# Kernel optimization log

Hardware: AMD Instinct MI355X
Metric: run time of the kernel (lower is better)

Reference implementation:

```python
import math
import jax, jax.numpy as jnp
from jax import lax

D_MODEL = 1024
BATCH = 8
SEQ = 8192
DEPTH = 2

GRID_W = 64
MEM_TOKENS = 256
HEAD_DIM = 64
D_MIX = D_MODEL
NA_DIM = D_MIX // 4
NA_HEADS = NA_DIM // HEAD_DIM
NA_WIN_ROWS = 8
NA_WIN_COLS = 16
SSD_DIM = D_MIX // 2
SSD_HEADS = SSD_DIM // HEAD_DIM
SSD_GROUPS = 2
SSD_STATE = 64
SSD_CONV = 5
SSD_CHUNK = 128
SSD_CONV_DIM = SSD_DIM + 2 * SSD_GROUPS * SSD_STATE
S5_DIM = D_MIX - NA_DIM - SSD_DIM
S5_GROUP_CH = 16
S5_GROUPS = S5_DIM // S5_GROUP_CH
S5_STATE = 64
XA_HEADS = 4
XA_HEAD_DIM = D_MODEL // XA_HEADS
D_FF = 4 * D_MODEL
IN_SIZES = (NA_DIM, NA_DIM, NA_DIM, SSD_DIM, SSD_CONV_DIM, 2 * SSD_HEADS, S5_DIM)
D_IN_PROJ = sum(IN_SIZES)
LN_EPS = 1e-5
NEG_BIG = -1e30
DEEPNORM_ALPHA = (2 * DEPTH) ** 0.25
DEEPNORM_BETA = (8 * DEPTH) ** -0.25


def _split_cols(t, sizes):
    offs, acc = [], 0
    for s in sizes[:-1]:
        acc += s
        offs.append(acc)
    return jnp.split(t, offs, axis=-1)


def layernorm(x, g, b):
    xf = x.astype(jnp.float32)
    mu = jnp.mean(xf, axis=-1, keepdims=True)
    var = jnp.mean(jnp.square(xf - mu), axis=-1, keepdims=True)
    y = (xf - mu) * lax.rsqrt(var + LN_EPS) * g.astype(jnp.float32) + b.astype(jnp.float32)
    return y.astype(x.dtype)


def neighbourhood_attention(q, k, v, rpb):
    bsz, t, nh, dh = q.shape
    rows = t // GRID_W
    wr = min(NA_WIN_ROWS, rows)
    q = q.reshape(bsz, rows, GRID_W, nh, dh)
    k = k.reshape(bsz, rows, GRID_W, nh, dh)
    v = v.reshape(bsz, rows, GRID_W, nh, dh)
    r = jnp.arange(rows)
    r0 = jnp.clip(r - wr // 2, 0, rows - wr)
    row_idx = r0[:, None] + jnp.arange(wr)[None, :]
    kg = jnp.take(k, row_idx, axis=1)
    vg = jnp.take(v, row_idx, axis=1)
    c = jnp.arange(GRID_W)
    c0 = jnp.clip(c - NA_WIN_COLS // 2, 0, GRID_W - NA_WIN_COLS)
    col_mask = (c[None, :] >= c0[:, None]) & (c[None, :] < c0[:, None] + NA_WIN_COLS)
    ri = row_idx - r[:, None] + (NA_WIN_ROWS - 1)
    ci = jnp.clip(c[None, :] - c[:, None], -(NA_WIN_COLS - 1), NA_WIN_COLS - 1) + (NA_WIN_COLS - 1)
    bias = rpb.astype(jnp.float32)[:, ri[:, None, :, None], ci[None, :, None, :]]
    s = jnp.einsum('brqhd,brjkhd->bhrqjk', q, kg).astype(jnp.float32) * (dh ** -0.5) + bias
    s = jnp.where(col_mask[:, None, :], s, NEG_BIG)
    p = jax.nn.softmax(s.reshape(bsz, nh, rows, GRID_W, wr * GRID_W), axis=-1)
    p = p.reshape(bsz, nh, rows, GRID_W, wr, GRID_W).astype(v.dtype)
    o = jnp.einsum('bhrqjk,brjkhd->brqhd', p, vg)
    return o.reshape(bsz, t, nh * dh)


def ssd_scan(x, dt, a, bm, cm):
    bsz, t, nh, hp = x.shape
    nc = t // SSD_CHUNK
    qc = SSD_CHUNK
    rep = nh // SSD_GROUPS
    xdt = (x * dt[..., None]).reshape(bsz, nc, qc, nh, hp)
    bg = bm.reshape(bsz, nc, qc, SSD_GROUPS, SSD_STATE)
    cg = cm.reshape(bsz, nc, qc, SSD_GROUPS, SSD_STATE)
    acs = jnp.cumsum((dt * a).reshape(bsz, nc, qc, nh), axis=2)
    acs_h = acs.transpose(0, 3, 1, 2)
    seg = acs_h[..., :, None] - acs_h[..., None, :]
    tril = jnp.tril(jnp.ones((qc, qc), dtype=bool))
    decay_ls = jnp.exp(jnp.where(tril, seg, -jnp.inf))
    cb = jnp.repeat(jnp.einsum('bclgn,bcsgn->bgcls', cg, bg), rep, axis=1)
    y_diag = jnp.einsum('bhcls,bcshp->bclhp', cb * decay_ls, xdt)
    bh = jnp.repeat(bg, rep, axis=3)
    ch = jnp.repeat(cg, rep, axis=3)
    decay_to_end = jnp.exp(acs[:, :, -1:, :] - acs)
    states = jnp.einsum('bcshn,bcshp->bchpn', bh * decay_to_end[..., None], xdt)
    chunk_decay = jnp.exp(acs[:, :, -1, :])

    def step(h, inp):
        s_c, d_c = inp
        return h * d_c[:, :, None, None] + s_c, h

    h0 = jnp.zeros((bsz, nh, hp, SSD_STATE), jnp.float32)
    _, prev = lax.scan(step, h0, (states.transpose(1, 0, 2, 3, 4), chunk_decay.transpose(1, 0, 2)))
    prev = prev.transpose(1, 0, 2, 3, 4)
    y_off = jnp.einsum('bclhn,bchpn->bclhp', ch * jnp.exp(acs)[..., None], prev)
    return (y_diag + y_off).reshape(bsz, t, nh, hp)


def ssd_mixer(z, xbc, dt_raw, conv_w, conv_b, dt_bias, a_log, d_skip, norm_w):
    bsz, t, _ = z.shape
    xbc = lax.conv_general_dilated(
        xbc, conv_w[:, None, :].astype(xbc.dtype), window_strides=(1,),
        padding=[(SSD_CONV // 2, SSD_CONV // 2)], dimension_numbers=('NWC', 'WIO', 'NWC'),
        feature_group_count=SSD_CONV_DIM)
    xbc = jax.nn.silu((xbc + conv_b).astype(jnp.float32))
    xs, bm, cm = jnp.split(xbc, [SSD_DIM, SSD_DIM + SSD_GROUPS * SSD_STATE], axis=-1)
    xs = xs.reshape(bsz, t, SSD_HEADS, HEAD_DIM)
    bm = bm.reshape(bsz, t, SSD_GROUPS, SSD_STATE)
    cm = cm.reshape(bsz, t, SSD_GROUPS, SSD_STATE)
    dt = jax.nn.softplus(dt_raw.astype(jnp.float32).reshape(bsz, t, 2, SSD_HEADS) + dt_bias.astype(jnp.float32))
    a = -jnp.exp(a_log.astype(jnp.float32))
    flip = lambda u: jnp.flip(u, axis=1)
    y_fwd = ssd_scan(xs, dt[:, :, 0], a[0], bm, cm)
    y_bwd = flip(ssd_scan(flip(xs), flip(dt[:, :, 1]), a[1], flip(bm), flip(cm)))
    y = y_fwd + y_bwd + d_skip.astype(jnp.float32)[:, None] * xs
    y = y.reshape(bsz, t, SSD_DIM) * jax.nn.silu(z.astype(jnp.float32))
    y = y * lax.rsqrt(jnp.mean(jnp.square(y), axis=-1, keepdims=True) + LN_EPS) * norm_w.astype(jnp.float32)
    return y.astype(z.dtype)


def _cmul_scan_op(e1, e2):
    a1r, a1i, b1r, b1i = e1
    a2r, a2i, b2r, b2i = e2
    return (a2r * a1r - a2i * a1i,
            a2r * a1i + a2i * a1r,
            a2r * b1r - a2i * b1i + b2r,
            a2r * b1i + a2i * b1r + b2i)


def s5_mixer(u, lam_re, lam_im, log_dt, b_re, b_im, c_re, c_im, d_skip, glu_w, glu_b):
    bsz, t, _ = u.shape
    uf = u.astype(jnp.float32)
    ug = uf.reshape(bsz, t, S5_GROUPS, S5_GROUP_CH).transpose(1, 0, 2, 3)
    y = d_skip.astype(jnp.float32) * uf
    for direction in range(2):
        dt = jnp.exp(log_dt[direction].astype(jnp.float32))[:, None]
        lr = lam_re[direction].astype(jnp.float32)
        li = lam_im[direction].astype(jnp.float32)
        mag = jnp.exp(lr * dt)
        ar, ai = mag * jnp.cos(li * dt), mag * jnp.sin(li * dt)
        den = lr * lr + li * li
        fr = ((ar - 1.0) * lr + ai * li) / den
        fi = (ai * lr - (ar - 1.0) * li) / den
        br, bi = b_re[direction].astype(jnp.float32), b_im[direction].astype(jnp.float32)
        bbr = fr[..., None] * br - fi[..., None] * bi
        bbi = fr[..., None] * bi + fi[..., None] * br
        bu_re = jnp.einsum('gph,tbgh->tbgp', bbr, ug)
        bu_im = jnp.einsum('gph,tbgh->tbgp', bbi, ug)
        a_re = jnp.broadcast_to(ar, (t, 1, S5_GROUPS, S5_STATE))
        a_im = jnp.broadcast_to(ai, (t, 1, S5_GROUPS, S5_STATE))
        _, _, xr, xi = lax.associative_scan(_cmul_scan_op, (a_re, a_im, bu_re, bu_im),
                                            axis=0, reverse=(direction == 1))
        yd = (jnp.einsum('ghp,tbgp->btgh', c_re[direction].astype(jnp.float32), xr)
              - jnp.einsum('ghp,tbgp->btgh', c_im[direction].astype(jnp.float32), xi))
        y = y + yd.reshape(bsz, t, S5_DIM)
    g = jax.nn.gelu(y)
    out = g * jax.nn.sigmoid(g @ glu_w.astype(jnp.float32) + glu_b.astype(jnp.float32))
    return out.astype(u.dtype)


def hybrid_mixer(h, w_in, rpb, conv_w, conv_b, dt_bias, a_log, d_ssd, ssd_norm_w,
                 lam_re, lam_im, log_dt, b_re, b_im, c_re, c_im, d_s5, glu_w, glu_b, w_out):
    bsz, t, _ = h.shape
    proj = h @ w_in
    q, k, v, z, xbc, dt_raw, u = _split_cols(proj, IN_SIZES)
    heads = lambda a: a.reshape(bsz, t, NA_HEADS, HEAD_DIM)
    o_na = neighbourhood_attention(heads(q), heads(k), heads(v), rpb).astype(h.dtype)
    o_ssd = ssd_mixer(z, xbc, dt_raw, conv_w, conv_b, dt_bias, a_log, d_ssd, ssd_norm_w)
    o_s5 = s5_mixer(u, lam_re, lam_im, log_dt, b_re, b_im, c_re, c_im, d_s5, glu_w, glu_b)
    mixed = jnp.concatenate([o_na, o_ssd, o_s5], axis=-1)
    return mixed @ w_out


def cross_attention(h, mem, wq, wk, wv, wo):
    bsz, t, _ = h.shape
    m = mem.shape[1]
    q = (h @ wq).reshape(bsz, t, XA_HEADS, XA_HEAD_DIM)
    k = (mem @ wk).reshape(bsz, m, XA_HEADS, XA_HEAD_DIM)
    v = (mem @ wv).reshape(bsz, m, XA_HEADS, XA_HEAD_DIM)
    s = jnp.einsum('bthd,bmhd->bhtm', q, k).astype(jnp.float32) * (XA_HEAD_DIM ** -0.5)
    p = jax.nn.softmax(s, axis=-1).astype(v.dtype)
    o = jnp.einsum('bhtm,bmhd->bthd', p, v).reshape(bsz, t, XA_HEADS * XA_HEAD_DIM)
    return o @ wo


def squared_relu_mlp(h, w1, w2):
    return jnp.square(jax.nn.relu(h @ w1)) @ w2


def setup_inputs(seed: int = 0) -> dict:
    key = jax.random.key(seed)
    ks = jax.random.split(key, 48)
    f32 = jnp.float32
    L = DEPTH

    def normal(k, shape, scale):
        return scale * jax.random.normal(k, shape, f32)

    def uniform(k, shape, lo, hi):
# ... rest of the reference not shown
```

## Files before the change

### kernel.hip

```cpp
#include <hip/hip_runtime.h>
#include <hip/hip_cooperative_groups.h>
#include <cstdio>
#include <cstdint>
namespace cg = cooperative_groups;

#define LAS __attribute__((address_space(3)))
typedef unsigned short bf16_t;
typedef short bf16x8 __attribute__((ext_vector_type(8)));
typedef float f32x4 __attribute__((ext_vector_type(4)));
typedef float f32x2 __attribute__((ext_vector_type(2)));
typedef unsigned u32x4 __attribute__((ext_vector_type(4)));
typedef unsigned u32x2 __attribute__((ext_vector_type(2)));

constexpr int B_ = 8, T_ = 8192, D_ = 1024, M_ = B_ * T_, NP = 2320, NPP = 2560, FF_ = 4096, MEMT = 256;
constexpr float LN_EPS = 1e-5f;
constexpr float ALPHA = 1.41421356237f;
constexpr int PQ = 0, PK = 256, PV = 512, PZ = 768, PX = 1280, PDT = 2048, PU = 2064;

constexpr size_t MiB = 1u << 20;
constexpr size_t WS_W = 1 * MiB, LWB = 32 * MiB;
constexpr size_t OW_IN = 0, OW_OUT = 5 * MiB, OW_Q = 7 * MiB, OW_K = 9 * MiB, OW_V = 11 * MiB, OW_O = 13 * MiB, OW_1 = 15 * MiB, OW_2 = 23 * MiB, OW_GLU = 31 * MiB;
constexpr size_t WS_MEMB = 65 * MiB, WS_KM = 69 * MiB, WS_VMT = 77 * MiB, WS_TM = 85 * MiB, WS_SM = 93 * MiB, WS_MISC = 97 * MiB;
constexpr size_t WS_HB = 100 * MiB, WS_PROJ = 228 * MiB, WS_MIXED = 518 * MiB, WS_CONV = 646 * MiB, WS_HID = 228 * MiB;
constexpr size_t WS_S = 228 * MiB, WS_QB = 484 * MiB, WS_OB = 612 * MiB, WS_ST = 744 * MiB, WS_UX = 872 * MiB, WS_S5S = 936 * MiB, WS_SL = 1000 * MiB, WS_END = 1004 * MiB;
// ... 152 lines not shown
    static constexpr bool PERM = true;
    bf16_t* C; int ldc; size_t cS1, cS2; LAS float* red;
    __device__ __forceinline__ void operator()(const Acc& acc, const Unit& u, int wr, int wc, int fr, int fq) const {
        asm volatile("" : "+v"(fr), "+v"(fq));
        LAS float* red2 = red + 1024;
        float mx[2][4];
#pragma unroll
        for (int ai = 0; ai < 2; ++ai)
#pragma unroll
            for (int m = 0; m < 4; ++m) { float v = -1e30f;
#pragma unroll
                for (int bj = 0; bj < 2; ++bj)
#pragma unroll
                    for (int n = 0; n < 2; ++n) { const f32x4 x = acc[ai][bj][m][n]; v = fmaxf(v, fmaxf(fmaxf(x[0], x[1]), fmaxf(x[2], x[3]))); }
                v = fmaxf(v, __shfl_xor(v, 16)); v = fmaxf(v, __shfl_xor(v, 32));
                if (fq == 0) red[(ai * HALF + wr * 64 + m * 16 + fr) * 4 + wc] = v; }
        asm volatile("s_waitcnt lgkmcnt(0)" ::: "memory"); __builtin_amdgcn_s_barrier(); asm volatile("" ::: "memory");
        float sm[2][4];
#pragma unroll
        for (int ai = 0; ai < 2; ++ai)
#pragma unroll
            for (int m = 0; m < 4; ++m) { const f32x4 r4 = *(const LAS f32x4*)(red + (ai * HALF + wr * 64 + m * 16 + fr) * 4);
                const float M = fmaxf(fmaxf(r4[0], r4[1]), fmaxf(r4[2], r4[3])); mx[ai][m] = M; float s = 0.f;
#pragma unroll
                for (int bj = 0; bj < 2; ++bj)
#pragma unroll
                    for (int n = 0; n < 2; ++n) { const f32x4 x = acc[ai][bj][m][n]; s += (__expf(x[0] - M) + __expf(x[1] - M)) + (__expf(x[2] - M) + __expf(x[3] - M)); }
                s += __shfl_xor(s, 16); s += __shfl_xor(s, 32);
                if (fq == 0) red2[(ai * HALF + wr * 64 + m * 16 + fr) * 4 + wc] = s; }
        asm volatile("s_waitcnt lgkmcnt(0)" ::: "memory"); __builtin_amdgcn_s_barrier(); asm volatile("" ::: "memory");
        bf16_t* base = C + u.b1 * cS1 + u.b2 * cS2;
        const int row0 = u.pm * BM + wr * 64 + fr, col0 = wc * 32 + 8 * fq;
#pragma unroll
        for (int ai = 0; ai < 2; ++ai)
#pragma unroll
            for (int m = 0; m < 4; ++m) { const f32x4 r4 = *(const LAS f32x4*)(red2 + (ai * HALF + wr * 64 + m * 16 + fr) * 4);
                const float inv = 1.f / ((r4[0] + r4[1]) + (r4[2] + r4[3])), M = mx[ai][m];
                bf16_t* rowp = base + (size_t)(row0 + ai * HALF + m * 16) * ldc + col0;
#pragma unroll
                for (int bj = 0; bj < 2; ++bj) { const f32x4 v0 = acc[ai][bj][m][0], v1 = acc[ai][bj][m][1];
                    u32x4 w; w.x = pk2(__expf(v0[0] - M) * inv, __expf(v0[1] - M) * inv); w.y = pk2(__expf(v0[2] - M) * inv, __expf(v0[3] - M) * inv);
                    w.z = pk2(__expf(v1[0] - M) * inv, __expf(v1[1] - M) * inv); w.w = pk2(__expf(v1[2] - M) * inv, __expf(v1[3] - M) * inv);
                    *(u32x4*)(rowp + bj * HALF) = w; }
                asm volatile("" ::: "memory"); }
    }
};


__device__ __forceinline__ void row_stats(const float* SL, size_t row, float& mu, float& rs) {
    const f32x4 a = *(const f32x4*)(SL + row * 8), b = *(const f32x4*)(SL + row * 8 + 4);
    const float S = (a[0] + a[2]) + (b[0] + b[2]), Q = (a[1] + a[3]) + (b[1] + b[3]);
    mu = S * (1.f / D_); rs = rsqrtf(fmaxf(Q * (1.f / D_) - mu * mu, 0.f) + LN_EPS);
}
template <bool FIRST> struct EpiResidLN {
    static constexpr bool PERM = false;
    float* H; bf16_t* HB; const float* SLr; float* SLw; const LAS float* gl; const float* unused_; LAS float* red; float alpha;
    __device__ __forceinline__ void operator()(const Acc& acc, const Unit& u, int wr, int wc, int fr, int fq) const {
        asm volatile("" : "+v"(fr), "+v"(fq));
        const int col0 = u.pn * BM + wc * 32 + 4 * fq;
        const size_t rowb = (size_t)u.pm * BM + wr * 64 + fr;
        f32x4 hA[4], hB[4], sna = (f32x4){0.f, 0.f, 0.f, 0.f}, snb = (f32x4){0.f, 0.f, 0.f, 0.f};
        if (!FIRST) { sna = *(const f32x4*)(SLr + rowb * 8); snb = *(const f32x4*)(SLr + rowb * 8 + 4); }
#pragma unroll
        for (int q = 0; q < 4; ++q) { hA[q] = *(const f32x4*)(H + rowb * D_ + col0 + (q >> 1) * HALF + (q & 1) * 16); hB[q] = *(const f32x4*)(H + (rowb + 16) * D_ + col0 + (q >> 1) * HALF + (q & 1) * 16); }
#pragma unroll
        for (int i = 0; i < 8; ++i) { const int ai = i >> 2, m = i & 3; const int rl = ai * HALF + wr * 64 + m * 16 + fr; const size_t row = (size_t)u.pm * BM + rl;
                float mu = 0.f, rs = 1.f;
                if (!FIRST) { const float S = (sna[0] + sna[2]) + (snb[0] + snb[2]), Q = (sna[1] + sna[3]) + (snb[1] + snb[3]); mu = S * (1.f / D_); rs = rsqrtf(fmaxf(Q * (1.f / D_) - mu * mu, 0.f) + LN_EPS); }
                f32x4 hc[4];
#pragma unroll
                for (int q = 0; q < 4; ++q) { hc[q] = hA[q]; hA[q] = hB[q]; }
                if (i < 7) { const size_t rown = rowb + ((i + 1) >> 2) * HALF + ((i + 1) & 3) * 16;
                    if (!FIRST) { sna = *(const f32x4*)(SLr + rown * 8); snb = *(const f32x4*)(SLr + rown * 8 + 4); } }
                if (i < 6) { const size_t rown = rowb + ((i + 2) >> 2) * HALF + ((i + 2) & 3) * 16;
#pragma unroll
                    for (int q = 0; q < 4; ++q) hB[q] = *(const f32x4*)(H + rown * D_ + col0 + (q >> 1) * HALF + (q & 1) * 16); }
                float sm = 0.f, sq = 0.f; float* hp = H + row * D_ + col0; bf16_t* bp = HB + row * D_ + col0;
#pragma unroll
                for (int q = 0; q < 4; ++q) { const int bj = q >> 1, n = q & 1, co = bj * HALF + n * 16; f32x4 h = hc[q];
                        if (!FIRST) { const f32x4 g = *(const LAS f32x4*)(gl + col0 + co), b = *(const LAS f32x4*)(gl + D_ + col0 + co); h = (h - mu) * rs * g + b; }
                        const f32x4 pre = h * alpha + acc[ai][bj][m][n]; *(f32x4*)(hp + co) = pre;
                        if (HB) { u32x2 w; w.x = pk2(pre[0], pre[1]); w.y = pk2(pre[2], pre[3]); *(u32x2*)(bp + co) = w; }
                        sm += (pre[0] + pre[1]) + (pre[2] + pre[3]); sq += (pre[0] * pre[0] + pre[1] * pre[1]) + (pre[2] * pre[2] + pre[3] * pre[3]); }
                sm += __shfl_xor(sm, 16); sm += __shfl_xor(sm, 32); sq += __shfl_xor(sq, 16); sq += __shfl_xor(sq, 32);
                if (fq == 0) *(LAS f32x2*)(red + (rl * 4 + wc) * 2) = (f32x2){sm, sq};
                asm volatile("" ::: "memory"); }
        asm volatile("s_waitcnt lgkmcnt(0)" ::: "memory"); __builtin_amdgcn_s_barrier(); asm volatile("" ::: "memory");
        const int t = (wr * 4 + wc) * 64 + fq * 16 + fr;
        if (t < 256) { const f32x4 p0 = *(const LAS f32x4*)(red + t * 8), p1 = *(const LAS f32x4*)(red + t * 8 + 4);
            *(f32x2*)(SLw + ((size_t)u.pm * BM + t) * 8 + u.pn * 2) = (f32x2){(p0[0] + p0[2]) + (p1[0] + p1[2]), (p0[1] + p0[3]) + (p1[1] + p1[3])}; }
    }
};
template <int ACT> struct EpiStoreLN {
    static constexpr bool PERM = true;
    bf16_t* C; int ldc; int ncols; float scale; const float* SLr; const float* CS; const float* CB;
    __device__ __forceinline__ void operator()(const Acc& acc, const Unit& u, int wr, int wc, int fr, int fq) const {
        asm volatile("" : "+v"(fr), "+v"(fq));
        const int row0 = u.pm * BM + wr * 64 + fr, col0 = u.pn * BM + wc * 32 + 8 * fq;
        f32x4 cs[2][2], cbv[2][2];
#pragma unroll
        for (int bj = 0; bj < 2; ++bj) { const int c = col0 + bj * HALF; cs[bj][0] = *(const f32x4*)(CS + c); cs[bj][1] = *(const f32x4*)(CS + c + 4); cbv[bj][0] = *(const f32x4*)(CB + c); cbv[bj][1] = *(const f32x4*)(CB + c + 4); }
        f32x4 sna = *(const f32x4*)(SLr + (size_t)row0 * 8), snb = *(const f32x4*)(SLr + (size_t)row0 * 8 + 4);
#pragma unroll
        for (int i = 0; i < 8; ++i) { const int ai = i >> 2, m = i & 3; const size_t row = (size_t)(row0 + ai * HALF + m * 16);
            const float S = (sna[0] + sna[2]) + (snb[0] + snb[2]), Q = (sna[1] + sna[3]) + (snb[1] + snb[3]); const float mu = S * (1.f / D_), rs = rsqrtf(fmaxf(Q * (1.f / D_) - mu * mu, 0.f) + LN_EPS);
            if (i < 7) { const size_t rown = (size_t)(row0 + ((i + 1) >> 2) * HALF + ((i + 1) & 3) * 16); sna = *(const f32x4*)(SLr + rown * 8); snb = *(const f32x4*)(SLr + rown * 8 + 4); }
            bf16_t* rowp = C + row * ldc + col0;
#pragma unroll
            for (int bj = 0; bj < 2; ++bj) { const int c = col0 + bj * HALF;
                f32x4 v0 = (acc[ai][bj][m][0] - cs[bj][0] * mu) * rs + cbv[bj][0], v1 = (acc[ai][bj][m][1] - cs[bj][1] * mu) * rs + cbv[bj][1];
                if (ACT == 1) {
#pragma unroll
                    for (int e = 0; e < 4; ++e) { float a0 = fmaxf(v0[e], 0.f), a1 = fmaxf(v1[e], 0.f); v0[e] = a0 * a0; v1[e] = a1 * a1; } }
                v0 = v0 * scale; v1 = v1 * scale;
                u32x4 w; w.x = pk2(v0[0], v0[1]); w.y = pk2(v0[2], v0[3]); w.z = pk2(v1[0], v1[1]); w.w = pk2(v1[2], v1[3]);
                if (c < ncols) *(u32x4*)(rowp + bj * HALF) = w; }
            asm volatile("" ::: "memory"); }
    }
};

template <class Epi>
__device__ __forceinline__ void gemm_phase(LAS unsigned char* lds, const Gemm g, const Sched& S, const Epi& E) {
    constexpr bool ALIGN_EPI = true;
    const int tid = ltid(), wid = __builtin_amdgcn_readfirstlane(tid >> 6), lane = tid & 63, wr = wid >> 2, wc = wid & 3, fr = lane & 15, fq = lane >> 4;
    int K_ = g.K; asm volatile("" : "+s"(K_)); const int K = K_, nt = K / BK;
    unsigned voffA[2], voffB[2];
#pragma unroll
    for (int i = 0; i < 2; ++i) { int R, C; stage_rc(tid * 16 + i * 8192, R, C); const int Rb = Epi::PERM ? ((R & ~31) + perm32(R & 31)) : R;
        voffA[i] = (unsigned)(R * g.lda + C) * 2u; voffB[i] = (unsigned)(Rb * g.ldb + C) * 2u; }
    const size_t kstep = (size_t)(BK * 2);
    const size_t hstepA = (size_t)HALF * g.lda * 2, hstepB = (size_t)HALF * g.ldb * 2;
    const unsigned ldsw = (unsigned)wid * 1024u;
    const int aoff = lds_byte(wr * 64 + fr, fq * 8), boff = lds_byte(wc * 32 + fr, fq * 8);
#define PG8_UA(u) ((const char*)g.A + ((size_t)(u).b1 * g.aS1 + (size_t)(u).b2 * g.aS2 + (size_t)(u).pm * BM * g.lda) * 2)
#define PG8_UB(u) ((const char*)g.Bt + ((size_t)(u).b1 * g.bS1 + (size_t)(u).b2 * g.bS2 + (size_t)(u).pn * BM * g.ldb) * 2)
// ... 81 lines not shown
       I_WOUT, I_LNMIX_G, I_LNMIX_B, I_WQ, I_WK, I_WV, I_WO, I_LNXA_G, I_LNXA_B, I_W1, I_W2, I_LNMLP_G, I_LNMLP_B };

__device__ __forceinline__ int opq(int i) { asm volatile("" : "+s"(i)); return i; }
__device__ __forceinline__ void transpose_item(const float* W, int K, int N, bf16_t* WT, LAS float* scr, int item, int nblk, int lane, const float* rs) {
    const int kb = item / nblk, nb = item % nblk, k0 = 64 * kb, n0 = 32 * nb;
    const int nn = n0 + (lane & 31);
#pragma unroll
    for (int i = 0; i < 32; ++i) { const int kk = 2 * i + (lane >> 5); scr[kk * 33 + (lane & 31)] = (nn < N) ? W[(size_t)(k0 + kk) * N + nn] * (rs ? rs[k0 + kk] : 1.f) : 0.f; }
    LDS_WAIT();
    const int c = lane & 7;
#pragma unroll
    for (int j = 0; j < 4; ++j) { const int n = (lane >> 3) + 8 * j; const LAS float* s = scr + (8 * c) * 33 + n;
        u32x4 o; o.x = pk2(s[0 * 33], s[1 * 33]); o.y = pk2(s[2 * 33], s[3 * 33]); o.z = pk2(s[4 * 33], s[5 * 33]); o.w = pk2(s[6 * 33], s[7 * 33]);
        *(u32x4*)(WT + (size_t)(n0 + n) * K + k0 + 8 * c) = o; }
    LDS_WAIT();
}
__device__ __forceinline__ void tr_matrix(const float* W, int K, int N, int nblk, bf16_t* WT, LAS float* scr, int gw, int NGW, int lane, const float* rs = nullptr) {
    const int nitems = (K / 64) * nblk;
    for (int it = gw; it < nitems; it += NGW) transpose_item(W, K, N, WT, scr, it, nblk, lane, rs);
}
__device__ __forceinline__ void ln_row(const float* xrow, float* hrow, bf16_t* brow, const float* gam, const float* bet, int lane) {
    const f32x4* xr = (const f32x4*)xrow + lane;
    f32x4 v[4]; float s = 0.f;
#pragma unroll
    for (int j = 0; j < 4; ++j) { v[j] = xr[64 * j]; s += (v[j].x + v[j].y) + (v[j].z + v[j].w); }
    const float mean = wave_sum(s) * (1.f / D_); float s2 = 0.f;
#pragma unroll
    for (int j = 0; j < 4; ++j) { v[j] = v[j] - mean; s2 += (v[j].x * v[j].x + v[j].y * v[j].y) + (v[j].z * v[j].z + v[j].w * v[j].w); }
    const float rstd = rsqrtf(wave_sum(s2) * (1.f / D_) + LN_EPS);
    f32x4* ho = (f32x4*)hrow + lane; u32x2* bo = (u32x2*)brow + lane;
#pragma unroll
    for (int j = 0; j < 4; ++j) { const f32x4 g = ((const f32x4*)gam)[lane + 64 * j], b = ((const f32x4*)bet)[lane + 64 * j];
        const f32x4 y = v[j] * rstd * g + b; ho[64 * j] = y; u32x2 w; w.x = pk2(y.x, y.y); w.y = pk2(y.z, y.w); bo[64 * j] = w; }
}

__device__ __forceinline__ void ln_row2(const float* x0, const float* x1, float* h0, float* h1, bf16_t* b0, bf16_t* b1, const float* gam, const float* bet, int lane) {
    const f32x4* xr0 = (const f32x4*)x0 + lane; const f32x4* xr1 = (const f32x4*)x1 + lane;
    f32x4 v[4], w[4]; float s = 0.f, t = 0.f;
#pragma unroll
    for (int j = 0; j < 4; ++j) { v[j] = xr0[64 * j]; w[j] = xr1[64 * j]; }
#pragma unroll
    for (int j = 0; j < 4; ++j) { s += (v[j].x + v[j].y) + (v[j].z + v[j].w); t += (w[j].x + w[j].y) + (w[j].z + w[j].w); }
#pragma unroll
    for (int o = 1; o < 64; o <<= 1) { s += __shfl_xor(s, o); t += __shfl_xor(t, o); }
    const float m0 = s * (1.f / D_), m1 = t * (1.f / D_); float s2 = 0.f, t2 = 0.f;
#pragma unroll
    for (int j = 0; j < 4; ++j) { v[j] = v[j] - m0; w[j] = w[j] - m1; s2 += (v[j].x * v[j].x + v[j].y * v[j].y) + (v[j].z * v[j].z + v[j].w * v[j].w); t2 += (w[j].x * w[j].x + w[j].y * w[j].y) + (w[j].z * w[j].z + w[j].w * w[j].w); }
#pragma unroll
    for (int o = 1; o < 64; o <<= 1) { s2 += __shfl_xor(s2, o); t2 += __shfl_xor(t2, o); }
    const float r0 = rsqrtf(s2 * (1.f / D_) + LN_EPS), r1 = rsqrtf(t2 * (1.f / D_) + LN_EPS);
    f32x4* ho0 = (f32x4*)h0 + lane; f32x4* ho1 = (f32x4*)h1 + lane; u32x2* bo0 = (u32x2*)b0 + lane; u32x2* bo1 = (u32x2*)b1 + lane;
#pragma unroll
    for (int j = 0; j < 4; ++j) { const f32x4 g = ((const f32x4*)gam)[lane + 64 * j], b = ((const f32x4*)bet)[lane + 64 * j];
        const f32x4 y0 = v[j] * r0 * g + b, y1 = w[j] * r1 * g + b; ho0[64 * j] = y0; ho1[64 * j] = y1;
        if (b0) { u32x2 p; p.x = pk2(y0.x, y0.y); p.y = pk2(y0.z, y0.w); bo0[64 * j] = p; p.x = pk2(y1.x, y1.y); p.y = pk2(y1.z, y1.w); bo1[64 * j] = p; } }
}
__device__ __forceinline__ void s5_item(const Args& a, LAS unsigned char* lds, int item, int tid) {
    const int j = item & 15, g = (item >> 4) & 15, l = item >> 8;
    LAS f32x2* Ap = (LAS f32x2*)(lds + 73728);
    LAS f32x2* Bb = (LAS f32x2*)(lds + 73728 + 17408);
    LAS f32x2* Cc = (LAS f32x2*)(lds + 73728 + 17408 + 16384);
    for (int e = tid; e < 2 * 17 * 64; e += 512) { const int p = e & 63, d = (e >> 6) % 17, dir = e / (17 * 64);
        const int gi = (l * 2 + dir) * 16 + g; const float dt = expf(gp(a.in[I_LOGDT])[gi]); const float lr = gp(a.in[I_LRE])[gi * 64 + p], li = gp(a.in[I_LIM])[gi * 64 + p];
        const float mag = expf((float)d * lr * dt); const float th = (float)d * (li * dt); Ap[e] = (f32x2){mag * cosf(th), mag * sinf(th)}; }
    for (int e = tid; e < 2 * 64 * 16; e += 512) { const int h = e & 15, p = (e >> 4) & 63, dir = e >> 10;
        const int gi = (l * 2 + dir) * 16 + g; const float dt = expf(gp(a.in[I_LOGDT])[gi]); const float lr = gp(a.in[I_LRE])[gi * 64 + p], li = gp(a.in[I_LIM])[gi * 64 + p];
        const float mag = expf(lr * dt); const float ar = mag * cosf(li * dt), ai = mag * sinf(li * dt); const float den = lr * lr + li * li;
        const float fr = ((ar - 1.f) * lr + ai * li) / den, fi = (ai * lr - (ar - 1.f) * li) / den;
        const float br = gp(a.in[I_BRE])[((size_t)gi * 64 + p) * 16 + h], bi = gp(a.in[I_BIM])[((size_t)gi * 64 + p) * 16 + h];
        Bb[e] = (f32x2){fr * br - fi * bi, fr * bi + fi * br}; }
    for (int e = tid; e < 2 * 16 * 64; e += 512) { const int p = e & 63, h = (e >> 6) & 15, dir = e >> 10;
        const int gi = (l * 2 + dir) * 16 + g; Cc[e] = (f32x2){gp(a.in[I_CRE])[((size_t)gi * 16 + h) * 64 + p], gp(a.in[I_CIM])[((size_t)gi * 16 + h) * 64 + p]}; }
    __syncthreads();
    bf16_t* TM = (bf16_t*)(lptr(a.ws) + WS_TM) + ((size_t)(l * 16 + g) * 256 + j * 16) * 512;
    for (int e = tid; e < 16 * 512; e += 512) { const int k = e & 511, ho = e >> 9; float v = 0.f;
        if (k < 256) { const int i = k >> 4, hi = k & 15;
            if (i <= j) { const int dd = j - i; float s = 0.f;
                for (int p = 0; p < 64; ++p) { const f32x2 c = Cc[(0 * 16 + ho) * 64 + p], ap = Ap[(0 * 17 + dd) * 64 + p], bb = Bb[(0 * 64 + p) * 16 + hi];
                    const float wr_ = c.x * ap.x - c.y * ap.y, wi_ = c.x * ap.y + c.y * ap.x; s += wr_ * bb.x - wi_ * bb.y; }
                v += s; }
            if (i >= j) { const int dd = i - j; float s = 0.f;
                for (int p = 0; p < 64; ++p) { const f32x2 c = Cc[(1 * 16 + ho) * 64 + p], ap = Ap[(1 * 17 + dd) * 64 + p], bb = Bb[(1 * 64 + p) * 16 + hi];
                    const float wr_ = c.x * ap.x - c.y * ap.y, wi_ = c.x * ap.y + c.y * ap.x; s += wr_ * bb.x - wi_ * bb.y; }
                v += s; }
            if (i == j && hi == ho) v += gp(a.in[I_S5D])[l * 256 + g * 16 + ho];
        } else { const int dir = (k >= 384), p = ((k - 256) & 127) >> 1, ri = k & 1; const int dd = dir ? 16 - j : j + 1;
            const f32x2 c = Cc[(dir * 16 + ho) * 64 + p], ap = Ap[(dir * 17 + dd) * 64 + p];
            v = ri ? -(c.x * ap.y + c.y * ap.x) : (c.x * ap.x - c.y * ap.y); }
        TM[(size_t)ho * 512 + k] = (bf16_t)f2bf(v); }
    bf16_t* SM = (bf16_t*)(lptr(a.ws) + WS_SM) + ((size_t)(l * 16 + g) * 256 + j * 16) * 256;
    for (int e = tid; e < 16 * 256; e += 512) { const int k = e & 255, nn = e >> 8, n = j * 16 + nn; const int dir = n >> 7, p = (n & 127) >> 1, ri = n & 1, i = k >> 4, hi = k & 15;
        const int dd = dir ? i : 15 - i; const f32x2 ap = Ap[(dir * 17 + dd) * 64 + p], bb = Bb[(dir * 64 + p) * 16 + hi];
        const float v = ri ? (ap.x * bb.y + ap.y * bb.x) : (ap.x * bb.x - ap.y * bb.y);
        SM[(size_t)nn * 256 + k] = (bf16_t)f2bf(v); }
    if (j == 0 && tid < 128) { const int dir = tid >> 6, p = tid & 63; ((f32x2*)(lptr(a.ws) + WS_MISC))[((l * 2 + dir) * 16 + g) * 64 + p] = Ap[(dir * 17 + 16) * 64 + p]; }
    __syncthreads();
}

__device__ __forceinline__ void prologue(const Args& a, LAS unsigned char* lds, int G) {
    const int tid = ltid(), lane = tid & 63, wave = tid >> 6;
    const int gw = lbid() * 8 + wave, NGW = G * 8;
    LAS float* scr = (LAS float*)(lds + wave * 8448);
    for (int l = 0; l < 2; ++l) {
        unsigned char* wb = lptr(a.ws) + WS_W + l * LWB;
        tr_matrix(gp(a.in[I_WIN]) + (size_t)l * D_ * NP, D_, NP, NPP / 32, (bf16_t*)(wb + OW_IN), scr, gw, NGW, lane, l == 1 ? gp(a.in[I_LNMLP_G]) : nullptr);
        tr_matrix(gp(a.in[I_WOUT]) + (size_t)l * D_ * D_, D_, D_, 32, (bf16_t*)(wb + OW_OUT), scr, gw, NGW, lane);
        tr_matrix(gp(a.in[I_WQ]) + (size_t)l * D_ * D_, D_, D_, 32, (bf16_t*)(wb + OW_Q), scr, gw, NGW, lane, gp(a.in[I_LNMIX_G]) + l * D_);
        tr_matrix(gp(a.in[I_WK]) + (size_t)l * D_ * D_, D_, D_, 32, (bf16_t*)(wb + OW_K), scr, gw, NGW, lane);
        tr_matrix(gp(a.in[I_WV]) + (size_t)l * D_ * D_, D_, D_, 32, (bf16_t*)(wb + OW_V), scr, gw, NGW, lane);
        tr_matrix(gp(a.in[I_WO]) + (size_t)l * D_ * D_, D_, D_, 32, (bf16_t*)(wb + OW_O), scr, gw, NGW, lane);
        tr_matrix(gp(a.in[I_W1]) + (size_t)l * D_ * FF_, D_, FF_, 128, (bf16_t*)(wb + OW_1), scr, gw, NGW, lane, gp(a.in[I_LNXA_G]) + l * D_);
        tr_matrix(gp(a.in[I_W2]) + (size_t)l * FF_ * D_, FF_, D_, 32, (bf16_t*)(wb + OW_2), scr, gw, NGW, lane);
        tr_matrix(gp(a.in[I_GLUW]) + (size_t)l * 256 * 256, 256, 256, 8, (bf16_t*)(wb + OW_GLU), scr, gw, NGW, lane);
    }
    { const int gt = lbid() * 512 + tid, NT = G * 512; const f32x4* src = (const f32x4*)gp(a.in[I_MEM]); u32x2* dst = (u32x2*)(lptr(a.ws) + WS_MEMB);
      for (int i = gt; i < B_ * MEMT * D_ / 4; i += NT) { const f32x4 v = src[i]; u32x2 w; w.x = pk2(v.x, v.y); w.y = pk2(v.z, v.w); dst[i] = w; } }
    __syncthreads();
    for (int it = lbid(); it < 512; it += G) s5_item(a, lds, it, tid);
    { const float* X = gp(a.in[I_X]); float* H = lptr(a.out); bf16_t* HBp = (bf16_t*)(lptr(a.ws) + WS_HB);
      for (int m = gw; m < M_ / 2; m += NGW) { const size_t r0 = (size_t)m * D_, r1 = (size_t)(m + M_ / 2) * D_;
          ln_row2(X + r0, X + r1, H + r0, H + r1, HBp + r0, HBp + r1, gp(a.in[I_LNIN_G]), gp(a.in[I_LNIN_B]), lane); } }
}


__device__ __forceinline__ float* cs_ptr(unsigned char* ws, int l, int set) {
    float* base = (float*)(ws + WS_MISC + MISC_CS) + (size_t)l * 16384;
    return base + (set == 0 ? 0 : set == 1 ? 2048 : 10240);
}
__device__ __forceinline__ void colsum_set(const bf16_t* WT, int N, const float* gam, const float* bet, float* CS, int gw, int NGW, int lane) {
    for (int n = gw; n < N; n += NGW) { const bf16_t* r = WT + (size_t)n * D_; float s = 0.f, c = 0.f;
#pragma unroll
        for (int j = 0; j < 2; ++j) { const int k = (lane + 64 * j) * 8; const u32x4 v = *(const u32x4*)(r + k);
            const f32x4 g0 = *(const f32x4*)(gam + k), g1 = *(const f32x4*)(gam + k + 4), b0 = *(const f32x4*)(bet + k), b1 = *(const f32x4*)(bet + k + 4);
            const float w[8] = {bflo(v.x), bfhi(v.x), bflo(v.y), bfhi(v.y), bflo(v.z), bfhi(v.z), bflo(v.w), bfhi(v.w)};
            s += ((w[0] + w[1]) + (w[2] + w[3])) + ((w[4] + w[5]) + (w[6] + w[7]));
            c += w[0] * (b0[0] / g0[0]) + w[1] * (b0[1] / g0[1]) + w[2] * (b0[2] / g0[2]) + w[3] * (b0[3] / g0[3]) + w[4] * (b1[0] / g1[0]) + w[5] * (b1[1] / g1[1]) + w[6] * (b1[2] / g1[2]) + w[7] * (b1[3] / g1[3]); }
        s = wave_sum(s); c = wave_sum(c);
        if (lane == 0) { CS[n] = s; CS[N + n] = c; } }
}
__device__ __forceinline__ void colsum_phase(const Args& a, int G) {
    const int tid = ltid(), lane = tid & 63, gw = lbid() * 8 + (tid >> 6), NGW = G * 8;
    unsigned char* ws = lptr(a.ws);
    for (int l = 0; l < 2; ++l) { unsigned char* wb = ws + WS_W + (size_t)l * LWB;
        colsum_set((const bf16_t*)(wb + OW_Q), D_, gp(a.in[I_LNMIX_G]) + l * D_, gp(a.in[I_LNMIX_B]) + l * D_, cs_ptr(ws, l, 0), gw, NGW, lane);
        colsum_set((const bf16_t*)(wb + OW_1), FF_, gp(a.in[I_LNXA_G]) + l * D_, gp(a.in[I_LNXA_B]) + l * D_, cs_ptr(ws, l, 1), gw, NGW, lane);
        if (l == 1) colsum_set((const bf16_t*)(wb + OW_IN), NPP, gp(a.in[I_LNMLP_G]), gp(a.in[I_LNMLP_B]), cs_ptr(ws, l, 2), gw, NGW, lane); }
}
__device__ __forceinline__ void na_phase(const bf16_t* PROJ, bf16_t* MIXED, const float* rpb, int G) {
    const int tid = ltid();
    for (int it = lbid(); it < 512; it += G) {
        const int h = it & 3, rg = (it >> 2) & 15, b = it >> 6;
        const int r = rg * 8 + (tid >> 6), c = tid & 63;
        const size_t row = (size_t)b * T_ + r * 64 + c;
        float q[64], o[64];
        { const u32x4* qp = (const u32x4*)(PROJ + row * NP + PQ + h * 64);
#pragma unroll
          for (int i = 0; i < 8; ++i) { const u32x4 v = qp[i]; q[8 * i + 0] = bflo(v.x) * 0.125f; q[8 * i + 1] = bfhi(v.x) * 0.125f; q[8 * i + 2] = bflo(v.y) * 0.125f; q[8 * i + 3] = bfhi(v.y) * 0.125f;
              q[8 * i + 4] = bflo(v.z) * 0.125f; q[8 * i + 5] = bfhi(v.z) * 0.125f; q[8 * i + 6] = bflo(v.w) * 0.125f; q[8 * i + 7] = bfhi(v.w) * 0.125f; } }
#pragma unroll
        for (int d = 0; d < 64; ++d) o[d] = 0.f;
        const int r0 = min(max(r - 4, 0), 120), c0 = min(max(c - 8, 0), 48);
        float mx = -1e30f, lsum = 0.f;
        const float* rp = rpb + h * 15 * 31;
#pragma unroll 1
        for (int kk = 0; kk < 128; ++kk) {
            const int kr = kk >> 4, kc = kk & 15;
            const int krow = r0 + kr;
            const bf16_t* kptr = PROJ + ((size_t)b * T_ + krow * 64 + c0 + kc) * NP + PK + h * 64;
            const u32x4* kp = (const u32x4*)kptr; float acc = 0.f;
#pragma unroll
            for (int i = 0; i < 8; ++i) { const u32x4 v = kp[i];
                acc += q[8 * i + 0] * bflo(v.x) + q[8 * i + 1] * bfhi(v.x) + q[8 * i + 2] * bflo(v.y) + q[8 * i + 3] * bfhi(v.y)
                     + q[8 * i + 4] * bflo(v.z) + q[8 * i + 5] * bfhi(v.z) + q[8 * i + 6] * bflo(v.w) + q[8 * i + 7] * bfhi(v.w); }
            int dc = c0 + kc - c; dc = min(max(dc, -15), 15);
// ... 529 lines not shown
    if (threadIdx.x < 16) bst[threadIdx.x] = 0u;
    __syncthreads();
    XcdBarrier xbar; xbar.bar = (unsigned*)(a.ws + 4096); xbar.x = 0; xbar.st = bst;
    if (a.coop) xbar = xcd_barrier_post((unsigned*)(a.ws + 4096), bst);
    for (int ph = a.ph_lo; ph < a.ph_hi; ++ph) {
    int G = gridDim.x; asm volatile("" : "+s"(G)); const int bx = lbid();
    bf16_t* HB = (bf16_t*)(lptr(a.ws) + WS_HB); bf16_t* PROJ = (bf16_t*)(lptr(a.ws) + WS_PROJ); bf16_t* MIXED = (bf16_t*)(lptr(a.ws) + WS_MIXED); bf16_t* CONV = (bf16_t*)(lptr(a.ws) + WS_CONV);
    bf16_t* UX = (bf16_t*)(lptr(a.ws) + WS_UX); bf16_t* MEMB = (bf16_t*)(lptr(a.ws) + WS_MEMB); bf16_t* KM = (bf16_t*)(lptr(a.ws) + WS_KM); bf16_t* VMT = (bf16_t*)(lptr(a.ws) + WS_VMT);
    bf16_t* QB = (bf16_t*)(lptr(a.ws) + WS_QB); bf16_t* OB = (bf16_t*)(lptr(a.ws) + WS_OB); bf16_t* HID = (bf16_t*)(lptr(a.ws) + WS_HID);
    float* SL0 = (float*)(lptr(a.ws) + WS_SL); float* SL1 = SL0 + (size_t)M_ * 8;
        if (ph == 0) { if (PHX(100)) prologue(a, lds, G); }
        else {
            const int l = (ph - 1) / 17, s = (ph - 1) % 17;
            unsigned char* wb = lptr(a.ws) + WS_W + (size_t)l * LWB;
            pg8::Sched S;
            if (s == 0 && PHX(0)) {
                if (l == 0) {
                    { pg8::Gemm g{MEMB, (const bf16_t*)(lptr(a.ws) + WS_W + OW_K), D_, D_, D_, 0, 0, LWB / 2, 0}; S.init(8, 4, 2, 1, G, bx);
                      pg8::EpiStore<0> E{KM, D_, (size_t)B_ * MEMT * D_, 0, 1 << 30, 1.f}; pg8::gemm_phase(lds, g, S, E); }
                    { pg8::Gemm g{(const bf16_t*)(lptr(a.ws) + WS_W + OW_V), MEMB, D_, D_, D_, LWB / 2, 0, 0, (size_t)MEMT * D_}; S.init(4, 1, 2, 8, G, bx);
                      pg8::EpiStore<0> E{VMT, MEMT, (size_t)B_ * D_ * MEMT, (size_t)D_ * MEMT, 1 << 30, 1.f}; pg8::gemm_phase(lds, g, S, E); }
                }
                pg8::Gemm g{HB, (const bf16_t*)(wb + OW_IN), D_, D_, D_, 0, 0, 0, 0}; S.init(M_ / 256, NPP / 256, 1, 1, G, bx);
                if (l == 0) { pg8::EpiStore<0> E{PROJ, NP, 0, 0, NP, 1.f}; pg8::gemm_phase(lds, g, S, E); }
                else { float* cs = cs_ptr(lptr(a.ws), 1, 2); pg8::EpiStoreLN<0> E{PROJ, NP, NP, 1.f, SL0  , cs, cs + NPP}; pg8::gemm_phase(lds, g, S, E); }
            } else if (s == 1 && PHX(1)) {
                if (l == 0) colsum_phase(a, G);
                na_phase2(PROJ, MIXED, gp(a.in[I_RPB]) + l * 4 * 15 * 31, lds, G);
#ifndef NO_CONV
                conv_phase(PROJ, CONV, gp(a.in[I_CONVW]) + l * 5 * 768, gp(a.in[I_CONVB]) + l * 768, G);
#endif
                s5_gather_phase(PROJ, UX, G);
            } else if (s == 2 && PHX(2)) {
                ssd_passA2(a, l, lds, G);
                __syncthreads();
                pg8::Gemm g{UX, (const bf16_t*)(lptr(a.ws) + WS_SM) + (size_t)l * 16 * 256 * 256, 512, 256, 256, (size_t)4096 * 512, 0, (size_t)256 * 256, 0}; S.init(16, 1, 16, 1, G, bx);
                pg8::EpiF32 E{(float*)(lptr(a.ws) + WS_S5S), 256, (size_t)4096 * 256, 0}; pg8::gemm_phase(lds, g, S, E);
            } else if (s == 3 && PHX(3)) {
                ssd_scan2(a, G);
                s5_scan(a, l, G);
            } else if (s == 4 && PHX(4)) {
#ifndef NO_PC
                ssd_passC2(a, l, lds, G);
#endif
                pg8::Gemm g{UX, (const bf16_t*)(lptr(a.ws) + WS_TM) + (size_t)l * 16 * 256 * 512, 512, 512, 512, (size_t)4096 * 512, 0, (size_t)256 * 512, 0}; S.init(16, 1, 16, 1, G, bx);
#ifndef NO_G4
                pg8::EpiS5Y E{MIXED}; pg8::gemm_phase(lds, g, S, E);
#endif
            } else if (s == 5 && PHX(5)) {
                pg8::Gemm g{MIXED + 768, (const bf16_t*)(wb + OW_GLU), D_, 256, 256, 0, 0, 0, 0}; S.init(M_ / 256, 1, 1, 1, G, bx);
                pg8::EpiGLU E{MIXED, gp(a.in[I_GLUB]) + l * 256}; pg8::gemm_phase(lds, g, S, E);
            } else if (s == 6 && PHX(6)) {
                pg8::Gemm g{MIXED, (const bf16_t*)(wb + OW_OUT), D_, D_, D_, 0, 0, 0, 0}; S.init(M_ / 256, 4, 1, 1, G, bx);
                if (l == 0) { pg8::EpiResidLN<true> E{lptr(a.out), HB, SL1, SL0, nullptr, nullptr, (LAS float*)(lds + 131072), ALPHA}; pg8::gemm_phase(lds, g, S, E); }
                else { const LAS float* gl = stage_gb(lds, gp(a.in[I_LNMLP_G]), gp(a.in[I_LNMLP_B])); pg8::EpiResidLN<false> E{lptr(a.out), HB, SL0, SL1, gl, nullptr, (LAS float*)(lds + 131072), ALPHA}; pg8::gemm_phase(lds, g, S, E); }
            } else if (s == 7 && PHX(7)) {
            } else if (s == 8 && PHX(8)) {
                pg8::Gemm g{HB, (const bf16_t*)(wb + OW_Q), D_, D_, D_, 0, 0, 0, 0}; S.init(M_ / 256, 4, 1, 1, G, bx);
                float* cs = cs_ptr(lptr(a.ws), l, 0); pg8::EpiStoreLN<0> E{QB, D_, 1 << 30, 0.0625f, l == 0 ? SL0 : SL1, cs, cs + D_}; pg8::gemm_phase(lds, g, S, E);
            } else if (s == 9 && PHX(9)) {
                pg8::Gemm g{QB, KM + (size_t)l * B_ * MEMT * D_, D_, D_, 256, (size_t)T_ * D_, 256, (size_t)MEMT * D_, 256}; S.init(T_ / 256, 1, 8, 4, G, bx);
                pg8::EpiSoftmax E{(bf16_t*)(lptr(a.ws) + WS_S), D_, (size_t)T_ * D_, 256, (LAS float*)(lds + 131072)}; pg8::gemm_phase(lds, g, S, E);
            } else if (s == 10 && PHX(10)) {
            } else if (s == 11 && PHX(11)) {
                pg8::Gemm g{(const bf16_t*)(lptr(a.ws) + WS_S), VMT + (size_t)l * B_ * D_ * MEMT, D_, MEMT, 256, (size_t)T_ * D_, 256, (size_t)D_ * MEMT, (size_t)256 * MEMT}; S.init(T_ / 256, 1, 8, 4, G, bx);
                pg8::EpiStore<0> E{OB, D_, (size_t)T_ * D_, 256, 1 << 30, 1.f}; pg8::gemm_phase(lds, g, S, E);
            } else if (s == 12 && PHX(12)) {
                pg8::Gemm g{OB, (const bf16_t*)(wb + OW_O), D_, D_, D_, 0, 0, 0, 0}; S.init(M_ / 256, 4, 1, 1, G, bx);
                const LAS float* gl = stage_gb(lds, gp(a.in[I_LNMIX_G]) + l * D_, gp(a.in[I_LNMIX_B]) + l * D_); pg8::EpiResidLN<false> E{lptr(a.out), HB, l == 0 ? SL0 : SL1, l == 0 ? SL1 : SL0, gl, nullptr, (LAS float*)(lds + 131072), ALPHA}; pg8::gemm_phase(lds, g, S, E);
            } else if (s == 13 && PHX(13)) {
            } else if (s == 14 && PHX(14)) {
                pg8::Gemm g{HB, (const bf16_t*)(wb + OW_1), D_, D_, D_, 0, 0, 0, 0}; S.init(M_ / 256, FF_ / 256, 1, 1, G, bx);
                float* cs = cs_ptr(lptr(a.ws), l, 1); pg8::EpiStoreLN<1> E{HID, FF_, 1 << 30, 1.f, l == 0 ? SL1 : SL0, cs, cs + FF_}; pg8::gemm_phase(lds, g, S, E);
            } else if (s == 15 && PHX(15)) {
                pg8::Gemm g{HID, (const bf16_t*)(wb + OW_2), FF_, FF_, FF_, 0, 0, 0, 0}; S.init(M_ / 256, 4, 1, 1, G, bx);
                const LAS float* gl = stage_gb(lds, gp(a.in[I_LNXA_G]) + l * D_, gp(a.in[I_LNXA_B]) + l * D_); pg8::EpiResidLN<false> E{lptr(a.out), l == 0 ? HB : (bf16_t*)nullptr, l == 0 ? SL1 : SL0, l == 0 ? SL0 : SL1, gl, nullptr, (LAS float*)(lds + 131072), ALPHA}; pg8::gemm_phase(lds, g, S, E);
            } else if (PHX(16)) {
                if (l == 1) ln_phase(a, gp(a.in[I_LNMLP_G]) + l * D_, gp(a.in[I_LNMLP_B]) + l * D_, G);
            }
        }
        if (ph + 1 < a.ph_hi) { const int s_ = (ph - 1) % 17; const bool empty_ = ph > 0 && (s_ == 7 || s_ == 10 || s_ == 13 || (s_ == 16 && ph < 18)); if (a.coop && !empty_) { if (a.ph_hi < 0) cg::this_grid().sync();   xcd_barrier(xbar); } }
    }
}

constexpr int NPHASES = 1 + 2 * 17;
#ifndef MULTI_LAUNCH
#define MULTI_LAUNCH 0
#endif

extern "C" void kernel_launch(void* const* d_in, const int* in_sizes, int n_in, void* d_out, int out_size, void* d_ws, size_t ws_size, hipStream_t stream) {
    static int grid = 0;
    if (grid == 0) {
        if (n_in != 35 || out_size != M_ * D_ || ws_size < WS_END) { fprintf(stderr, "kernel_launch: unexpected sizes n_in %d out %d ws %zu\n", n_in, out_size, ws_size); grid = -1; return; }
        int dev = 0, cus = 0, per_cu = 0;
        hipGetDevice(&dev); hipDeviceGetAttribute(&cus, hipDeviceAttributeMultiprocessorCount, dev);
        if (hipFuncSetAttribute((const void*)fwd, hipFuncAttributeMaxDynamicSharedMemorySize, LDS_BYTES) != hipSuccess) { fprintf(stderr, "kernel_launch: hipFuncSetAttribute failed\n"); grid = -1; return; }
        if (hipOccupancyMaxActiveBlocksPerMultiprocessor(&per_cu, (const void*)fwd, 512, LDS_BYTES) != hipSuccess || per_cu < 1) { fprintf(stderr, "kernel_launch: occupancy query says %d\n", per_cu); per_cu = 1; }
        (void)hipGetLastError();
        grid = cus * per_cu;
    }
    if (grid < 0) return;
    (void)hipMemsetAsync(d_ws, 0, 65536, stream);
    Args a{};
    for (int i = 0; i < 35; ++i) a.in[i] = (const float*)d_in[i];
    a.out = (float*)d_out; a.ws = (unsigned char*)d_ws;
#if MULTI_LAUNCH
    for (int ph = 0; ph < NPHASES; ++ph) { a.ph_lo = ph; a.ph_hi = ph + 1; a.coop = 0; hipLaunchKernelGGL(fwd, dim3(grid), dim3(512), LDS_BYTES, stream, a); }
#else
    a.ph_lo = 0; a.ph_hi = NPHASES; a.coop = 1;
    void* args[] = {&a};
    hipError_t e = hipLaunchCooperativeKernel((const void*)fwd, dim3(grid), dim3(512), args, LDS_BYTES, stream);
    if (e != hipSuccess) fprintf(stderr, "cooperative launch failed: %s (grid %d)\n", hipGetErrorString(e), grid);
#endif
}
```

Measured before the change: 6.708 ms.

## Carry residual stream in bf16 only, drop fp32 hidden-state writes except final

```diff
diff --git a/kernel.hip b/kernel.hip
--- a/kernel.hip
+++ b/kernel.hip
@@ -228,35 +228,36 @@
     const float S = (a[0] + a[2]) + (b[0] + b[2]), Q = (a[1] + a[3]) + (b[1] + b[3]);
     mu = S * (1.f / D_); rs = rsqrtf(fmaxf(Q * (1.f / D_) - mu * mu, 0.f) + LN_EPS);
 }
-template <bool FIRST> struct EpiResidLN {
+template <bool FIRST, bool LAST> struct EpiResidLN {
     static constexpr bool PERM = false;
     float* H; bf16_t* HB; const float* SLr; float* SLw; const LAS float* gl; const float* unused_; LAS float* red; float alpha;
     __device__ __forceinline__ void operator()(const Acc& acc, const Unit& u, int wr, int wc, int fr, int fq) const {
         asm volatile("" : "+v"(fr), "+v"(fq));
         const int col0 = u.pn * BM + wc * 32 + 4 * fq;
         const size_t rowb = (size_t)u.pm * BM + wr * 64 + fr;
-        f32x4 hA[4], hB[4], sna = (f32x4){0.f, 0.f, 0.f, 0.f}, snb = (f32x4){0.f, 0.f, 0.f, 0.f};
+        u32x2 hA[4], hB[4]; f32x4 sna = (f32x4){0.f, 0.f, 0.f, 0.f}, snb = (f32x4){0.f, 0.f, 0.f, 0.f};
         if (!FIRST) { sna = *(const f32x4*)(SLr + rowb * 8); snb = *(const f32x4*)(SLr + rowb * 8 + 4); }
 #pragma unroll
-        for (int q = 0; q < 4; ++q) { hA[q] = *(const f32x4*)(H + rowb * D_ + col0 + (q >> 1) * HALF + (q & 1) * 16); hB[q] = *(const f32x4*)(H + (rowb + 16) * D_ + col0 + (q >> 1) * HALF + (q & 1) * 16); }
+        for (int q = 0; q < 4; ++q) { hA[q] = *(const u32x2*)(HB + rowb * D_ + col0 + (q >> 1) * HALF + (q & 1) * 16); hB[q] = *(const u32x2*)(HB + (rowb + 16) * D_ + col0 + (q >> 1) * HALF + (q & 1) * 16); }
 #pragma unroll
         for (int i = 0; i < 8; ++i) { const int ai = i >> 2, m = i & 3; const int rl = ai * HALF + wr * 64 + m * 16 + fr; const size_t row = (size_t)u.pm * BM + rl;
                 float mu = 0.f, rs = 1.f;
                 if (!FIRST) { const float S = (sna[0] + sna[2]) + (snb[0] + snb[2]), Q = (sna[1] + sna[3]) + (snb[1] + snb[3]); mu = S * (1.f / D_); rs = rsqrtf(fmaxf(Q * (1.f / D_) - mu * mu, 0.f) + LN_EPS); }
-                f32x4 hc[4];
+                u32x2 hc[4];
 #pragma unroll
                 for (int q = 0; q < 4; ++q) { hc[q] = hA[q]; hA[q] = hB[q]; }
                 if (i < 7) { const size_t rown = rowb + ((i + 1) >> 2) * HALF + ((i + 1) & 3) * 16;
                     if (!FIRST) { sna = *(const f32x4*)(SLr + rown * 8); snb = *(const f32x4*)(SLr + rown * 8 + 4); } }
                 if (i < 6) { const size_t rown = rowb + ((i + 2) >> 2) * HALF + ((i + 2) & 3) * 16;
 #pragma unroll
-                    for (int q = 0; q < 4; ++q) hB[q] = *(const f32x4*)(H + rown * D_ + col0 + (q >> 1) * HALF + (q & 1) * 16); }
+                    for (int q = 0; q < 4; ++q) hB[q] = *(const u32x2*)(HB + rown * D_ + col0 + (q >> 1) * HALF + (q & 1) * 16); }
                 float sm = 0.f, sq = 0.f; float* hp = H + row * D_ + col0; bf16_t* bp = HB + row * D_ + col0;
 #pragma unroll
-                for (int q = 0; q < 4; ++q) { const int bj = q >> 1, n = q & 1, co = bj * HALF + n * 16; f32x4 h = hc[q];
+                for (int q = 0; q < 4; ++q) { const int bj = q >> 1, n = q & 1, co = bj * HALF + n * 16; f32x4 h = (f32x4){bflo(hc[q].x), bfhi(hc[q].x), bflo(hc[q].y), bfhi(hc[q].y)};
                         if (!FIRST) { const f32x4 g = *(const LAS f32x4*)(gl + col0 + co), b = *(const LAS f32x4*)(gl + D_ + col0 + co); h = (h - mu) * rs * g + b; }
-                        const f32x4 pre = h * alpha + acc[ai][bj][m][n]; *(f32x4*)(hp + co) = pre;
-                        if (HB) { u32x2 w; w.x = pk2(pre[0], pre[1]); w.y = pk2(pre[2], pre[3]); *(u32x2*)(bp + co) = w; }
+                        const f32x4 pre = h * alpha + acc[ai][bj][m][n];
+                        if (LAST) *(f32x4*)(hp + co) = pre;
+                        else { u32x2 w; w.x = pk2(pre[0], pre[1]); w.y = pk2(pre[2], pre[3]); *(u32x2*)(bp + co) = w; }
                         sm += (pre[0] + pre[1]) + (pre[2] + pre[3]); sq += (pre[0] * pre[0] + pre[1] * pre[1]) + (pre[2] * pre[2] + pre[3] * pre[3]); }
                 sm += __shfl_xor(sm, 16); sm += __shfl_xor(sm, 32); sq += __shfl_xor(sq, 16); sq += __shfl_xor(sq, 32);
                 if (fq == 0) *(LAS f32x2*)(red + (rl * 4 + wc) * 2) = (f32x2){sm, sq};
@@ -444,7 +445,7 @@
     f32x4* ho0 = (f32x4*)h0 + lane; f32x4* ho1 = (f32x4*)h1 + lane; u32x2* bo0 = (u32x2*)b0 + lane; u32x2* bo1 = (u32x2*)b1 + lane;
 #pragma unroll
     for (int j = 0; j < 4; ++j) { const f32x4 g = ((const f32x4*)gam)[lane + 64 * j], b = ((const f32x4*)bet)[lane + 64 * j];
-        const f32x4 y0 = v[j] * r0 * g + b, y1 = w[j] * r1 * g + b; ho0[64 * j] = y0; ho1[64 * j] = y1;
+        const f32x4 y0 = v[j] * r0 * g + b, y1 = w[j] * r1 * g + b; if (h0) { ho0[64 * j] = y0; ho1[64 * j] = y1; }
         if (b0) { u32x2 p; p.x = pk2(y0.x, y0.y); p.y = pk2(y0.z, y0.w); bo0[64 * j] = p; p.x = pk2(y1.x, y1.y); p.y = pk2(y1.z, y1.w); bo1[64 * j] = p; } }
 }
 __device__ __forceinline__ void s5_item(const Args& a, LAS unsigned char* lds, int item, int tid) {
@@ -511,7 +512,7 @@
     for (int it = lbid(); it < 512; it += G) s5_item(a, lds, it, tid);
     { const float* X = gp(a.in[I_X]); float* H = lptr(a.out); bf16_t* HBp = (bf16_t*)(lptr(a.ws) + WS_HB);
       for (int m = gw; m < M_ / 2; m += NGW) { const size_t r0 = (size_t)m * D_, r1 = (size_t)(m + M_ / 2) * D_;
-          ln_row2(X + r0, X + r1, H + r0, H + r1, HBp + r0, HBp + r1, gp(a.in[I_LNIN_G]), gp(a.in[I_LNIN_B]), lane); } }
+          ln_row2(X + r0, X + r1, (float*)nullptr, (float*)nullptr, HBp + r0, HBp + r1, gp(a.in[I_LNIN_G]), gp(a.in[I_LNIN_B]), lane); } }
 }
 
 
@@ -1147,8 +1148,8 @@
                 pg8::EpiGLU E{MIXED, gp(a.in[I_GLUB]) + l * 256}; pg8::gemm_phase(lds, g, S, E);
             } else if (s == 6 && PHX(6)) {
                 pg8::Gemm g{MIXED, (const bf16_t*)(wb + OW_OUT), D_, D_, D_, 0, 0, 0, 0}; S.init(M_ / 256, 4, 1, 1, G, bx);
-                if (l == 0) { pg8::EpiResidLN<true> E{lptr(a.out), HB, SL1, SL0, nullptr, nullptr, (LAS float*)(lds + 131072), ALPHA}; pg8::gemm_phase(lds, g, S, E); }
-                else { const LAS float* gl = stage_gb(lds, gp(a.in[I_LNMLP_G]), gp(a.in[I_LNMLP_B])); pg8::EpiResidLN<false> E{lptr(a.out), HB, SL0, SL1, gl, nullptr, (LAS float*)(lds + 131072), ALPHA}; pg8::gemm_phase(lds, g, S, E); }
+                if (l == 0) { pg8::EpiResidLN<true, false> E{lptr(a.out), HB, SL1, SL0, nullptr, nullptr, (LAS float*)(lds + 131072), ALPHA}; pg8::gemm_phase(lds, g, S, E); }
+                else { const LAS float* gl = stage_gb(lds, gp(a.in[I_LNMLP_G]), gp(a.in[I_LNMLP_B])); pg8::EpiResidLN<false, false> E{lptr(a.out), HB, SL0, SL1, gl, nullptr, (LAS float*)(lds + 131072), ALPHA}; pg8::gemm_phase(lds, g, S, E); }
             } else if (s == 7 && PHX(7)) {
             } else if (s == 8 && PHX(8)) {
                 pg8::Gemm g{HB, (const bf16_t*)(wb + OW_Q), D_, D_, D_, 0, 0, 0, 0}; S.init(M_ / 256, 4, 1, 1, G, bx);
@@ -1162,14 +1163,15 @@
                 pg8::EpiStore<0> E{OB, D_, (size_t)T_ * D_, 256, 1 << 30, 1.f}; pg8::gemm_phase(lds, g, S, E);
             } else if (s == 12 && PHX(12)) {
                 pg8::Gemm g{OB, (const bf16_t*)(wb + OW_O), D_, D_, D_, 0, 0, 0, 0}; S.init(M_ / 256, 4, 1, 1, G, bx);
-                const LAS float* gl = stage_gb(lds, gp(a.in[I_LNMIX_G]) + l * D_, gp(a.in[I_LNMIX_B]) + l * D_); pg8::EpiResidLN<false> E{lptr(a.out), HB, l == 0 ? SL0 : SL1, l == 0 ? SL1 : SL0, gl, nullptr, (LAS float*)(lds + 131072), ALPHA}; pg8::gemm_phase(lds, g, S, E);
+                const LAS float* gl = stage_gb(lds, gp(a.in[I_LNMIX_G]) + l * D_, gp(a.in[I_LNMIX_B]) + l * D_); pg8::EpiResidLN<false, false> E{lptr(a.out), HB, l == 0 ? SL0 : SL1, l == 0 ? SL1 : SL0, gl, nullptr, (LAS float*)(lds + 131072), ALPHA}; pg8::gemm_phase(lds, g, S, E);
             } else if (s == 13 && PHX(13)) {
             } else if (s == 14 && PHX(14)) {
                 pg8::Gemm g{HB, (const bf16_t*)(wb + OW_1), D_, D_, D_, 0, 0, 0, 0}; S.init(M_ / 256, FF_ / 256, 1, 1, G, bx);
                 float* cs = cs_ptr(lptr(a.ws), l, 1); pg8::EpiStoreLN<1> E{HID, FF_, 1 << 30, 1.f, l == 0 ? SL1 : SL0, cs, cs + FF_}; pg8::gemm_phase(lds, g, S, E);
             } else if (s == 15 && PHX(15)) {
                 pg8::Gemm g{HID, (const bf16_t*)(wb + OW_2), FF_, FF_, FF_, 0, 0, 0, 0}; S.init(M_ / 256, 4, 1, 1, G, bx);
-                const LAS float* gl = stage_gb(lds, gp(a.in[I_LNXA_G]) + l * D_, gp(a.in[I_LNXA_B]) + l * D_); pg8::EpiResidLN<false> E{lptr(a.out), l == 0 ? HB : (bf16_t*)nullptr, l == 0 ? SL1 : SL0, l == 0 ? SL0 : SL1, gl, nullptr, (LAS float*)(lds + 131072), ALPHA}; pg8::gemm_phase(lds, g, S, E);
+                const LAS float* gl = stage_gb(lds, gp(a.in[I_LNXA_G]) + l * D_, gp(a.in[I_LNXA_B]) + l * D_); if (l == 0) { pg8::EpiResidLN<false, false> E{lptr(a.out), HB, SL1, SL0, gl, nullptr, (LAS float*)(lds + 131072), ALPHA}; pg8::gemm_phase(lds, g, S, E); }
+                else { pg8::EpiResidLN<false, true> E{lptr(a.out), HB, SL0, SL1, gl, nullptr, (LAS float*)(lds + 131072), ALPHA}; pg8::gemm_phase(lds, g, S, E); }
             } else if (PHX(16)) {
                 if (l == 1) ln_phase(a, gp(a.in[I_LNMLP_G]) + l * D_, gp(a.in[I_LNMLP_B]) + l * D_, G);
             }
```

After: 6.247 ms. -6.9%, faster.
